# Optimization experiments

Hardware: AMD Instinct MI355X
Metric: run time of the kernel (lower is better)

## Reference

```python
"""Two layers of a hybrid decoder trunk with parallel head groups (Hymba-style).

Each layer applies sandwich-normalised sub-layers:
  x = x + RMSNorm_post(W_out [mLSTM | sliding-window GQA with sinks | differential attention](RMSNorm_pre(x) W_in))
  x = x + RMSNorm_post(squared-ReLU MLP(RMSNorm_pre(x)))
One combined input projection W_in supplies the columns of all three head groups.
Every mixer is causal.

Input  x: (BATCH, SEQ, D_MODEL) float32
Output  : (BATCH, SEQ, D_MODEL)
"""
import math
import jax, jax.numpy as jnp
from jax import lax

D_MODEL = 1024
BATCH = 8
SEQ = 8192
DEPTH = 2

HEAD_DIM = 64
M_HEADS = 4
M_DIM = 64
CONV_WIDTH = 4
CHUNK = 128
S_HEADS = 8
S_KV_HEADS = 2
WINDOW = 128
D_HEADS = 4
D_QK = 32
D_V = 64
Q_BLOCK = 128
ROPE_THETA = 10000.0
D_FF = 4 * D_MODEL
EPS = 1e-6

M_WIDTH = M_HEADS * M_DIM
S_WIDTH = S_HEADS * HEAD_DIM
S_KV_WIDTH = S_KV_HEADS * HEAD_DIM
D_QK_WIDTH = D_HEADS * 2 * D_QK
D_WIDTH = D_HEADS * D_V
MIX_WIDTH = M_WIDTH + S_WIDTH + D_WIDTH
SPLIT_SIZES = (M_WIDTH, M_WIDTH, M_WIDTH, M_WIDTH, M_HEADS, M_HEADS,
               S_WIDTH, S_KV_WIDTH, S_KV_WIDTH,
               D_QK_WIDTH, D_QK_WIDTH, D_WIDTH)
IN_WIDTH = sum(SPLIT_SIZES)


def rms_norm(x, g):
    xf = x.astype(jnp.float32)
    y = xf * lax.rsqrt(jnp.mean(xf * xf, axis=-1, keepdims=True) + EPS)
    return (y * g.astype(jnp.float32)).astype(x.dtype)


def rope(x, pos):
    d = x.shape[-1]
    half = d // 2
    inv = ROPE_THETA ** (-jnp.arange(half, dtype=jnp.float32) * 2.0 / d)
    ang = pos.astype(jnp.float32)[:, None] * inv[None, :]
    cos = jnp.cos(ang)[None, :, None, :]
    sin = jnp.sin(ang)[None, :, None, :]
    xf = x.astype(jnp.float32)
    x1, x2 = xf[..., :half], xf[..., half:]
    return jnp.concatenate([x1 * cos - x2 * sin, x2 * cos + x1 * sin], axis=-1).astype(x.dtype)


def split_columns(z):
    parts = []
    start = 0
    for size in SPLIT_SIZES:
        parts.append(z[..., start:start + size])
        start += size
    return parts


def causal_conv(x, w, b):
    K = w.shape[0]
    S = x.shape[1]
    xp = jnp.pad(x, ((0, 0), (K - 1, 0), (0, 0)))
    y = xp[:, 0:S, :] * w[0]
    for j in range(1, K):
        y = y + xp[:, j:j + S, :] * w[j]
    return y + b


def mlstm_chunkwise(q, k, v, i_pre, f_pre):
    """Stabilised mLSTM, chunkwise-parallel. q,k,v: (B,S,H,D); i_pre,f_pre: (B,S,H).
    C_t = f_t C_{t-1} + i_t v_t k_t^T, n_t = f_t n_{t-1} + i_t k_t,
    h~_t = C_t q_t / max(|n_t . q_t|, 1), i_t = exp(i_pre), f_t = sigmoid(f_pre).
    Returns h~: (B,S,H,D) float32."""
    B, S, H, D = q.shape
    L = CHUNK
    nC = S // L
    qf = q.astype(jnp.float32)
    kf = k.astype(jnp.float32) * (D ** -0.5)
    vf = v.astype(jnp.float32)
    logf = jax.nn.log_sigmoid(f_pre.astype(jnp.float32))
    ig = i_pre.astype(jnp.float32)

    def to_chunks(a):
        a = a.reshape((B, nC, L, H) + a.shape[3:])
        return jnp.moveaxis(a, (1, 3), (0, 2))

    causal = jnp.tril(jnp.ones((L, L), dtype=bool))

    def step(carry, xs):
        C, n, m = carry
        qc, kc, vc, ic, fc = xs
        b = jnp.cumsum(fc, axis=-1)
        dmat = b[..., :, None] - b[..., None, :] + ic[..., None, :]
        dmat = jnp.where(causal, dmat, -jnp.inf)
        inter = b + m[..., None]
        m_t = jnp.maximum(inter, jnp.max(dmat, axis=-1))
        w_intra = jnp.exp(dmat - m_t[..., None])
        sc = jnp.einsum('bhtd,bhsd->bhts', qc, kc) * w_intra
        a_inter = jnp.exp(inter - m_t)
        num = (a_inter[..., None] * jnp.einsum('bhvk,bhtk->bhtv', C, qc)
               + jnp.einsum('bhts,bhsv->bhtv', sc, vc))
        den = a_inter * jnp.einsum('bhk,bhtk->bht', n, qc) + jnp.sum(sc, axis=-1)
        h = num / jnp.maximum(jnp.abs(den), jnp.exp(-m_t))[..., None]
        b_last = b[..., -1]
        g = b_last[..., None] - b + ic
        m_new = jnp.maximum(b_last + m, jnp.max(g, axis=-1))
        w_state = jnp.exp(g - m_new[..., None])
        decay = jnp.exp(b_last + m - m_new)
        C_new = decay[..., None, None] * C + jnp.einsum('bhs,bhsv,bhsk->bhvk', w_state, vc, kc)
        n_new = decay[..., None] * n + jnp.einsum('bhs,bhsk->bhk', w_state, kc)
        return (C_new, n_new, m_new), h

    init = (jnp.zeros((B, H, D, D), jnp.float32),
            jnp.zeros((B, H, D), jnp.float32),
            jnp.zeros((B, H), jnp.float32))
    xs = (to_chunks(qf), to_chunks(kf), to_chunks(vf), to_chunks(ig), to_chunks(logf))
    _, h = lax.scan(step, init, xs)
    return jnp.moveaxis(h, (0, 2), (1, 3)).reshape(B, S, H, D)


def sliding_window_gqa(q, k, v, sinks):
    """Causal sliding-window GQA with per-head sink logits, banded blocks of WINDOW queries.
    q: (B,S,Hq,D), k,v: (B,S,Hkv,D), sinks: (Hq,). Key j visible to query t iff 0 <= t-j < WINDOW."""
    B, S, Hq, D = q.shape
    Hkv = k.shape[2]
    G = Hq // Hkv
    W = WINDOW
    nB = S // W
    qb = q.reshape(B, nB, W, Hkv, G, D)

    def band(a):
        ab = a.reshape(B, nB, W, Hkv, D)
        prev = jnp.pad(ab, ((0, 0), (1, 0), (0, 0), (0, 0), (0, 0)))[:, :-1]
        return jnp.concatenate([prev, ab], axis=2)

    kb, vb = band(k), band(v)
    s = jnp.einsum('bnqhgd,bnkhd->bnhgqk', qb, kb).astype(jnp.float32) * (D ** -0.5)
    qpos = jnp.arange(W)[:, None] + W
    kpos = jnp.arange(2 * W)[None, :]
    rel = qpos - kpos
    valid = (rel >= 0) & (rel < W)
    valid = valid[None] & ((jnp.arange(nB)[:, None, None] > 0) | (kpos[None] >= W))
    s = jnp.where(valid[None, :, None, None], s, -jnp.inf)
    sink = sinks.astype(jnp.float32).reshape(Hkv, G)[None, None, :, :, None]
    mx = jnp.maximum(jnp.max(s, axis=-1), sink)
    e = jnp.exp(s - mx[..., None])
    denom = jnp.sum(e, axis=-1) + jnp.exp(sink - mx)
    p = e / denom[..., None]
    o = jnp.einsum('bnhgqk,bnkhd->bnqhgd', p.astype(v.dtype), vb)
    return o.reshape(B, S, Hq, D)


def differential_attention(q, k, v, lam):
    """Causal differential attention over 128-query blocks.
    q,k: (B,S,H,2,Dqk), v: (B,S,H,Dv), lam: scalar. out = (softmax(q1k1) - lam softmax(q2k2)) v."""
    B, S, H, _, Dk = q.shape
    nQ = S // Q_BLOCK
    qb = jnp.moveaxis(q.reshape(B, nQ, Q_BLOCK, H, 2, Dk), 1, 0)
    kpos = jnp.arange(S)

    def block(args):
        qblk, i = args
        s = jnp.einsum('bqhmd,bkhmd->bhmqk', qblk, k).astype(jnp.float32) * (Dk ** -0.5)
        qpos = i * Q_BLOCK + jnp.arange(Q_BLOCK)
        s = jnp.where(kpos[None, :] <= qpos[:, None], s, -jnp.inf)
        p = jax.nn.softmax(s, axis=-1)
        a = p[:, :, 0] - lam * p[:, :, 1]
        return jnp.einsum('bhqk,bkhd->bqhd', a.astype(v.dtype), v)

    o = lax.map(block, (qb, jnp.arange(nQ)))
    return jnp.moveaxis(o, 0, 1).reshape(B, S, H, v.shape[-1])


def hybrid_layer(x, layer_idx, w_in, conv_w, conv_b, i_bias, f_bias, m_norm_g, sinks,
                 lam_q1, lam_k1, lam_q2, lam_k2, sub_g, w_out, w_up, w_down,
                 g_pre_mix, g_post_mix, g_pre_mlp, g_post_mlp):
    B, S, _ = x.shape
    pos = jnp.arange(S)
    h = rms_norm(x, g_pre_mix)
    z = h @ w_in
    mq, mk, mv, mo, mi, mf, sq, sk, sv, dq, dk, dv = split_columns(z)

    qk = jax.nn.silu(causal_conv(jnp.concatenate([mq, mk], axis=-1), conv_w, conv_b))
    m_q = qk[..., :M_WIDTH].reshape(B, S, M_HEADS, M_DIM)
    m_k = qk[..., M_WIDTH:].reshape(B, S, M_HEADS, M_DIM)
    m_v = mv.reshape(B, S, M_HEADS, M_DIM)
    h_m = mlstm_chunkwise(m_q, m_k, m_v, mi + i_bias, mf + f_bias)
    h_m = rms_norm(h_m, m_norm_g.reshape(M_HEADS, M_DIM)).reshape(B, S, M_WIDTH)
    out_m = (jax.nn.sigmoid(mo.astype(jnp.float32)) * h_m).astype(x.dtype)

    s_q = rope(sq.reshape(B, S, S_HEADS, HEAD_DIM), pos)
    s_k = rope(sk.reshape(B, S, S_KV_HEADS, HEAD_DIM), pos)
    s_v = sv.reshape(B, S, S_KV_HEADS, HEAD_DIM)
    out_s = sliding_window_gqa(s_q, s_k, s_v, sinks).reshape(B, S, S_WIDTH)

    d_q = rope(dq.reshape(B, S, D_HEADS * 2, D_QK), pos).reshape(B, S, D_HEADS, 2, D_QK)
    d_k = rope(dk.reshape(B, S, D_HEADS * 2, D_QK), pos).reshape(B, S, D_HEADS, 2, D_QK)
    d_v = dv.reshape(B, S, D_HEADS, D_V)
    lam_init = 0.8 - 0.6 * math.exp(-0.3 * layer_idx)
    lam = (jnp.exp(jnp.sum(lam_q1.astype(jnp.float32) * lam_k1.astype(jnp.float32)))
           - jnp.exp(jnp.sum(lam_q2.astype(jnp.float32) * lam_k2.astype(jnp.float32)))
           + lam_init)
    o_d = differential_attention(d_q, d_k, d_v, lam)
    out_d = (rms_norm(o_d, sub_g) * (1.0 - lam_init)).reshape(B, S, D_WIDTH).astype(x.dtype)

    mix = jnp.concatenate([out_m, out_s.astype(x.dtype), out_d], axis=-1) @ w_out
    x = x + rms_norm(mix, g_post_mix)

    h2 = rms_norm(x, g_pre_mlp)
    u = jnp.square(jax.nn.relu(h2 @ w_up))
    x = x + rms_norm(u @ w_down, g_post_mlp)
    return x


def setup_inputs(seed: int = 0) -> dict:
    key = jax.random.key(seed)
    ks = jax.random.split(key, 21)
    f32 = jnp.float32

    def nrm(k, shape, scale):
        return jax.random.normal(k, shape, f32) * scale

    def gain(k, shape):
        return 1.0 + 0.02 * jax.random.normal(k, shape, f32)

    return {
        'x': jax.random.normal(ks[0], (BATCH, SEQ, D_MODEL), f32),
        'w_in': nrm(ks[1], (DEPTH, D_MODEL, IN_WIDTH), D_MODEL ** -0.5),
        'conv_w': nrm(ks[2], (DEPTH, CONV_WIDTH, 2 * M_WIDTH), CONV_WIDTH ** -0.5),
        'conv_b': nrm(ks[3], (DEPTH, 2 * M_WIDTH), 0.01),
        'i_bias': nrm(ks[4], (DEPTH, M_HEADS), 0.1),
        'f_bias': 3.0 + nrm(ks[5], (DEPTH, M_HEADS), 0.5),
        'm_norm_g': gain(ks[6], (DEPTH, M_WIDTH)),
        'sinks': nrm(ks[7], (DEPTH, S_HEADS), 0.5),
        'lam_q1': nrm(ks[8], (DEPTH, D_QK), 0.1),
        'lam_k1': nrm(ks[9], (DEPTH, D_QK), 0.1),
        'lam_q2': nrm(ks[10], (DEPTH, D_QK), 0.1),
        'lam_k2': nrm(ks[11], (DEPTH, D_QK), 0.1),
        'sub_g': gain(ks[12], (DEPTH, D_V)),
        'w_out': nrm(ks[13], (DEPTH, MIX_WIDTH, D_MODEL), MIX_WIDTH ** -0.5),
        'w_up': nrm(ks[14], (DEPTH, D_MODEL, D_FF), D_MODEL ** -0.5),
        'w_down': nrm(ks[15], (DEPTH, D_FF, D_MODEL), D_FF ** -0.5),
        'g_pre_mix': gain(ks[16], (DEPTH, D_MODEL)),
        'g_post_mix': gain(ks[17], (DEPTH, D_MODEL)),
        'g_pre_mlp': gain(ks[18], (DEPTH, D_MODEL)),
        'g_post_mlp': gain(ks[19], (DEPTH, D_MODEL)),
    }


def reference(x, w_in, conv_w, conv_b, i_bias, f_bias, m_norm_g, sinks,
              lam_q1, lam_k1, lam_q2, lam_k2, sub_g, w_out, w_up, w_down,
              g_pre_mix, g_post_mix, g_pre_mlp, g_post_mlp):
    for l in range(DEPTH):
        x = hybrid_layer(x, l, w_in[l], conv_w[l], conv_b[l], i_bias[l], f_bias[l],
                         m_norm_g[l], sinks[l], lam_q1[l], lam_k1[l], lam_q2[l], lam_k2[l],
                         sub_g[l], w_out[l], w_up[l], w_down[l],
                         g_pre_mix[l], g_post_mix[l], g_pre_mlp[l], g_post_mlp[l])
    return x
```

## Files before the change

kernel.hip:

```cpp
#include <hip/hip_runtime.h>
#include <hip/hip_cooperative_groups.h>
#include <cstdio>
#include <cstdint>
namespace cg = cooperative_groups;

#ifndef PH_MASK
#define PH_MASK 0x3ff
#endif
#ifndef REP_MASK
#define REP_MASK 0
#endif
#ifndef ONE_LAUNCH
#define ONE_LAUNCH 1
#endif

#define LAS __attribute__((address_space(3)))
typedef unsigned short bf16_t;
typedef short bf16x8 __attribute__((ext_vector_type(8)));
typedef short s16x4 __attribute__((ext_vector_type(4)));
typedef float f32x4 __attribute__((ext_vector_type(4)));
typedef float f32x2 __attribute__((ext_vector_type(2)));
typedef float f32x16 __attribute__((ext_vector_type(16)));
typedef unsigned u32x4 __attribute__((ext_vector_type(4)));
typedef unsigned u32x2 __attribute__((ext_vector_type(2)));
// ... 27 lines not shown
constexpr int LDS_BYTES = 147456;

struct Params {
    const float* in[20];
    float* out;
    unsigned char* ws;
    int ph_lo, ph_hi;
};

__device__ __forceinline__ unsigned pk2(float lo, float hi) { f32x2 v = {lo, hi}; bf16x2_t b = __builtin_convertvector(v, bf16x2_t); return __builtin_bit_cast(unsigned, b); }
__device__ __forceinline__ bf16_t f2bf(float f) { return (bf16_t)(pk2(f, 0.f) & 0xffffu); }
__device__ __forceinline__ float bf2f(unsigned u16) { return __uint_as_float(u16 << 16); }
__device__ __forceinline__ float bflo(unsigned w) { return __uint_as_float(w << 16); }
__device__ __forceinline__ float bfhi(unsigned w) { return __uint_as_float(w & 0xffff0000u); }
__device__ __forceinline__ int crow(int i, int h) { return (i & 3) + 8 * (i >> 2) + 4 * h; }
__device__ __forceinline__ float wave_sum(float v) {
#pragma unroll
    for (int o = 1; o < 64; o <<= 1) v += __shfl_xor(v, o);
    return v;
}
__device__ __forceinline__ float swap_add(float v) { auto rr = __builtin_amdgcn_permlane32_swap(__float_as_uint(v), __float_as_uint(v), false, false); return __uint_as_float(rr[0]) + __uint_as_float(rr[1]); }
__device__ __forceinline__ float swap_max(float v) { auto rr = __builtin_amdgcn_permlane32_swap(__float_as_uint(v), __float_as_uint(v), false, false); return fmaxf(__uint_as_float(rr[0]), __uint_as_float(rr[1])); }
#define MFMA32(a, b, c) __builtin_amdgcn_mfma_f32_32x32x16_bf16((a), (b), (c), 0, 0, 0)
__device__ __forceinline__ bf16x8 pack8(const f32x16& x, int s) {
    u32x4 p; p.x = pk2(x[8 * s], x[8 * s + 1]); p.y = pk2(x[8 * s + 2], x[8 * s + 3]); p.z = pk2(x[8 * s + 4], x[8 * s + 5]); p.w = pk2(x[8 * s + 6], x[8 * s + 7]);
    return __builtin_bit_cast(bf16x8, p);
}
__device__ __forceinline__ bf16x8 lds16(lds_t p) { return *(const LAS bf16x8*)p; }
__device__ __forceinline__ bf16x8 lds8x2(lds_t p0, lds_t p1) { s16x4 a = *(const LAS s16x4*)p0, b = *(const LAS s16x4*)p1; return __builtin_shufflevector(a, b, 0, 1, 2, 3, 4, 5, 6, 7); }
__device__ __forceinline__ float sigmoidf_(float x) { return 1.f / (1.f + __expf(-x)); }
__device__ __forceinline__ float logsigmoidf_(float x) { return fminf(x, 0.f) - log1pf(__expf(-fabsf(x))); }

__device__ __forceinline__ int otid() { int t = threadIdx.x; asm volatile("" : "+v"(t)); return t; }
template <class T> __device__ __forceinline__ T* optr(T* p) { asm volatile("" : "+s"(p)); return p; }
namespace pg8 {
constexpr int BM = 256, BK = 64, HALF = 128, HTB = HALF * BK * 2, STAGE_BYTES = 8 * HTB, NXCD = 8, WGM = 8;
__host__ __device__ __forceinline__ int lds_byte(int r, int c) { const int st = (r >> 4) * 2 + (c >> 5), rr = r & 15, cc = c & 31, ob = rr * 64 + cc * 2; return st * 1024 + (ob ^ (((ob >> 9) & 1) << 5)); }
__host__ __device__ __forceinline__ void stage_rc(int b, int& R, int& C) { const int st = b / 1024, sb = b % 1024, swz = sb ^ (((sb >> 9) & 1) << 5); R = (st >> 1) * 16 + swz / 64; C = (st & 1) * 32 + (swz % 64) / 2; }
__host__ __device__ __forceinline__ int perm32(int rho) { const int n = rho >> 4, i = rho & 15; return 8 * (i >> 2) + 4 * n + (i & 3); }
struct Unit { int pm, pn; };
struct Gemm { const bf16_t* A; const bf16_t* Bt; int M, N, K; };
struct StaticOrder {
    int nM, nN, nwg, G, c;
    __host__ __device__ void init(int M, int N, int G_, int c_) { nM = M / BM; nN = N / BM; nwg = nM * nN; G = G_; c = c_; }
    __host__ __device__ bool next(int i, Unit& u) const {
        const long L = (long)i * G + c; if (L >= nwg) return false;
        int wgid = (int)L; { const int q = nwg / NXCD, r = nwg % NXCD, xcd = wgid % NXCD, off = wgid / NXCD; wgid = (xcd < r ? xcd * (q + 1) : r * (q + 1) + (xcd - r) * q) + off; }
        const int nig = WGM * nN, gid = wgid / nig, fm = gid * WGM, gsz = (nM - fm) < WGM ? (nM - fm) : WGM;
        u.pm = fm + ((wgid % nig) % gsz); u.pn = (wgid % nig) / gsz; return true;
    }
    __device__ __forceinline__ void a_ready(const Unit&) const {}
    __device__ __forceinline__ void done(const Unit&) const {}
};

template <int ACT> struct EpiRow {
    static constexpr bool PERM = true, AFTER_DRAIN = false;
    bf16_t* O; int ldc; const float* rs;
    __device__ __forceinline__ void operator()(const f32x4 (&acc)[2][2][4][2], const Unit& u, int wr, int wc, int fr, int fq) const {
        const int row0 = u.pm * BM + wr * 64 + fr, col0 = u.pn * BM + wc * 32 + 8 * fq;
#pragma unroll
        for (int ai = 0; ai < 2; ++ai)
#pragma unroll
            for (int m = 0; m < 4; ++m) { const int row = row0 + ai * HALF + m * 16; const float s = rs ? rs[row] : 1.f; bf16_t* rowp = O + (size_t)row * ldc + col0;
#pragma unroll
                for (int bj = 0; bj < 2; ++bj) { f32x4 v0 = acc[ai][bj][m][0] * s, v1 = acc[ai][bj][m][1] * s;
                    if (ACT == 1) {
#pragma unroll
// ... 192 lines not shown
#pragma unroll
    for (int j = 0; j < 4; ++j) o8[64 * j] = (u32x2){pk2(v[j].x, v[j].y), pk2(v[j].z, v[j].w)};
    if (lane == 0) *rs = 1.f / sqrtf(s * (1.f / DM) + EPS);
}
__device__ __forceinline__ void prologue(const Params& P, lds_t lds, int G) {
    const int tid = otid(), lane = tid & 63, wave = tid >> 6; unsigned char* const ws_ = optr(P.ws);
    LAS float* scr = (LAS float*)(lds + wave * 16384);
    const int gw = blockIdx.x * NWAVES + wave, NGW = G * NWAVES;
    constexpr int I_IN = (DM / 64) * (ZP / 32), I_OUT = (DM / 64) * (DM / 32), I_UP = (DM / 64) * (FF / 32), I_DN = (FF / 64) * (DM / 32), I_L = I_IN + I_OUT + I_UP + I_DN;
    for (int it = gw; it < 2 * I_L; it += NGW) {
        const int l = it / I_L; int r = it % I_L;
        unsigned char* wb = ws_ + WS_W + (size_t)l * W_LAYER;
        if (r < I_IN) { transpose_item<true>(P.in[1] + (size_t)l * DM * INW, DM, INW, ZP, P.in[16] + l * DM, (bf16_t*)(wb + W_IN), scr, r, lane); continue; } r -= I_IN;
        if (r < I_OUT) { transpose_item<false>(P.in[13] + (size_t)l * DM * DM, DM, DM, DM, nullptr, (bf16_t*)(wb + W_OUT), scr, r, lane); continue; } r -= I_OUT;
        if (r < I_UP) { transpose_item<false>(P.in[14] + (size_t)l * DM * FF, DM, FF, FF, P.in[18] + l * DM, (bf16_t*)(wb + W_UP), scr, r, lane); continue; } r -= I_UP;
        transpose_item<false>(P.in[15] + (size_t)l * FF * DM, FF, DM, DM, nullptr, (bf16_t*)(wb + W_DOWN), scr, r, lane);
    }
    f32x2* rope = (f32x2*)(ws_ + WS_ROPE);
    for (int e = blockIdx.x * NTHREADS + tid; e < SEQ * 32; e += G * NTHREADS) {
        const int pos = e >> 5, i = e & 31;
        const float inv = (float)exp(-(double)i * (9.210340371976184 / 32.0));
        const float ang = (float)pos * inv;
        float c, s; sincos_red((double)ang, c, s);
        rope[e] = (f32x2){c, s};
    }
    bf16_t* XB = (bf16_t*)(ws_ + WS_XB); float* RS = (float*)(ws_ + WS_RS);
    for (int m = gw; m < NTOK; m += NGW) row_to_bf16(P.in[0] + (size_t)m * DM, XB + (size_t)m * DM, RS + m, lane);
}

__device__ __forceinline__ void resid_pass(const Params& P, const float* gpost, bool last, int G) {
    const int tid = otid(), lane = tid & 63, wave = tid >> 6; unsigned char* const ws_ = optr(P.ws);
    const int gw = blockIdx.x * NWAVES + wave, NGW = G * NWAVES;
    const bf16_t* MIX = (const bf16_t*)(ws_ + WS_MIX); bf16_t* XB = (bf16_t*)(ws_ + WS_XB); float* RS = (float*)(ws_ + WS_RS);
    f32x4 gv[4];
#pragma unroll
    for (int j = 0; j < 4; ++j) gv[j] = ((const f32x4*)gpost)[lane + 64 * j];
    for (int m = gw; m < NTOK; m += NGW) {
        const u32x2* mr = (const u32x2*)(MIX + (size_t)m * DM) + lane;
        u32x2* xr = (u32x2*)(XB + (size_t)m * DM) + lane;
        f32x4 mv[4], bv[4]; float s = 0.f;
#pragma unroll
        for (int j = 0; j < 4; ++j) { const u32x2 w = mr[64 * j]; mv[j] = (f32x4){bflo(w.x), bfhi(w.x), bflo(w.y), bfhi(w.y)}; const u32x2 xw = xr[64 * j]; bv[j] = (f32x4){bflo(xw.x), bfhi(xw.x), bflo(xw.y), bfhi(xw.y)};
            s += (mv[j].x * mv[j].x + mv[j].y * mv[j].y) + (mv[j].z * mv[j].z + mv[j].w * mv[j].w); }
        s = wave_sum(s);
        const float r = 1.f / sqrtf(s * (1.f / DM) + EPS);
        float s2 = 0.f;
#pragma unroll
        for (int j = 0; j < 4; ++j) { bv[j] = bv[j] + mv[j] * r * gv[j]; s2 += (bv[j].x * bv[j].x + bv[j].y * bv[j].y) + (bv[j].z * bv[j].z + bv[j].w * bv[j].w); }
        if (last) {
            f32x4* orow = (f32x4*)(P.out + (size_t)m * DM) + lane;
#pragma unroll
            for (int j = 0; j < 4; ++j) orow[64 * j] = bv[j];
        } else {
            s2 = wave_sum(s2);
#pragma unroll
            for (int j = 0; j < 4; ++j) xr[64 * j] = (u32x2){pk2(bv[j].x, bv[j].y), pk2(bv[j].z, bv[j].w)};
            if (lane == 0) RS[m] = 1.f / sqrtf(s2 * (1.f / DM) + EPS);
        }
    }
}

__device__ __forceinline__ void mlstm_gates(const bf16_t* Z, size_t t0, int hh, float ib, float fb, LAS float* bc, LAS float* ig, int tid) {
    if (tid < 64) {
        const int lane = tid;
        const bf16_t* g0 = Z + (t0 + 2 * lane) * ZP + ZC_G; const bf16_t* g1 = g0 + ZP;
        const float i0 = bf2f(g0[hh]) + ib, i1 = bf2f(g1[hh]) + ib;
        const float l0 = logsigmoidf_(bf2f(g0[4 + hh]) + fb), l1 = logsigmoidf_(bf2f(g1[4 + hh]) + fb);
        float x = l0 + l1;
#pragma unroll
        for (int o = 1; o < 64; o <<= 1) { const float t = __shfl_up(x, o); if (lane >= o) x += t; }
        bc[2 * lane] = x - l1; bc[2 * lane + 1] = x; ig[2 * lane] = i0; ig[2 * lane + 1] = i1;
    }
}
__device__ __forceinline__ void conv8(const bf16_t* zp, int tseq, const float* cw, const float* cb, int ch, float scale, float (&y)[8]) {
    const f32x4 b0 = *(const f32x4*)(cb + ch), b1 = *(const f32x4*)(cb + ch + 4);
    y[0] = b0[0]; y[1] = b0[1]; y[2] = b0[2]; y[3] = b0[3]; y[4] = b1[0]; y[5] = b1[1]; y[6] = b1[2]; y[7] = b1[3];
#pragma unroll
    for (int j = 0; j < 4; ++j) {
        if (tseq - 3 + j >= 0) {
            const u32x4 w = *(const u32x4*)(zp - (size_t)(3 - j) * ZP);
            const f32x4 c0 = *(const f32x4*)(cw + j * 512 + ch), c1 = *(const f32x4*)(cw + j * 512 + ch + 4);
            y[0] += bflo(w.x) * c0[0]; y[1] += bfhi(w.x) * c0[1]; y[2] += bflo(w.y) * c0[2]; y[3] += bfhi(w.y) * c0[3];
            y[4] += bflo(w.z) * c1[0]; y[5] += bfhi(w.z) * c1[1]; y[6] += bflo(w.w) * c1[2]; y[7] += bfhi(w.w) * c1[3];
        }
    }
#pragma unroll
    for (int i = 0; i < 8; ++i) y[i] = y[i] * sigmoidf_(y[i]) * scale;
}
constexpr int TS128 = 264;
constexpr int RS64 = 144;
__device__ __forceinline__ void mlstm_a_item(const Params& P, int l, int item, lds_t lds) {
// ... 22 lines not shown
        for (int i = 0; i < 8; ++i) *(LAS bf16_t*)(VT + (8 * ch + i) * TS128 + s * 2) = f2bf(vv[i] * ws_);
    }
    __syncthreads();
    float* DC = (float*)(ws_ + WS_DC) + (size_t)item * 4096; float* DN = (float*)(ws_ + WS_DN) + (size_t)item * 64; float* DEC = (float*)(ws_ + WS_DEC);
    if (w < 4) {
        const int vt = w >> 1, kt = w & 1;
        f32x16 acc = {};
#pragma unroll
        for (int ks = 0; ks < 8; ++ks) {
            const bf16x8 a = lds16(VT + (32 * vt + r) * TS128 + (16 * ks + 8 * h) * 2);
            const bf16x8 bb = lds16(KT + (32 * kt + r) * TS128 + (16 * ks + 8 * h) * 2);
            acc = MFMA32(a, bb, acc);
        }
#pragma unroll
        for (int i = 0; i < 16; ++i) DC[(32 * vt + crow(i, h)) * 64 + 32 * kt + r] = acc[i];
    } else if (w == 4) {
        float sum = 0.f;
#pragma unroll 4
        for (int s8 = 0; s8 < 16; ++s8) {
            const u32x4 kw = *(const LAS u32x4*)(KT + lane * TS128 + s8 * 16);
            const f32x4 w0 = *(const LAS f32x4*)(wst + 8 * s8), w1 = *(const LAS f32x4*)(wst + 8 * s8 + 4);
            sum += bflo(kw.x) * w0[0] + bfhi(kw.x) * w0[1] + bflo(kw.y) * w0[2] + bfhi(kw.y) * w0[3] + bflo(kw.z) * w1[0] + bfhi(kw.z) * w1[1] + bflo(kw.w) * w1[2] + bfhi(kw.w) * w1[3];
        }
        DN[lane] = sum;
    } else if (w == 5 && lane == 0) DEC[item] = __expf(blast);
    __syncthreads();
}
__device__ __forceinline__ void mlstm_scan(const Params& P, int G) {
    unsigned char* const ws_ = optr(P.ws); const int tid = otid();
    const float* DC = (const float*)(ws_ + WS_DC); const float* DN = (const float*)(ws_ + WS_DN); const float* DEC = (const float*)(ws_ + WS_DEC);
    bf16_t* CS = (bf16_t*)(ws_ + WS_CS); float* NS = (float*)(ws_ + WS_NS);
    for (int ch = blockIdx.x * NTHREADS + tid; ch < 32 * 4160; ch += G * NTHREADS) {
        const int seq = ch / 4160, e = ch % 4160;
        float st = 0.f;
        if (e < 4096) {
#pragma unroll 8
            for (int c = 0; c < 64; ++c) { const int it = seq * 64 + c; CS[(size_t)it * 4096 + e] = f2bf(st); st = DEC[it] * st + DC[(size_t)it * 4096 + e]; }
        } else {
            const int k = e - 4096;
#pragma unroll 8
            for (int c = 0; c < 64; ++c) { const int it = seq * 64 + c; NS[it * 64 + k] = st; st = DEC[it] * st + DN[it * 64 + k]; }
        }
    }
}
__device__ __forceinline__ void mlstm_c_item(const Params& P, int l, int item, lds_t lds) {
    const int tid = otid(), lane = tid & 63, w = tid >> 6, r = lane & 31, h = lane >> 5; unsigned char* const ws_ = optr(P.ws);
    const int c = item & 63, hh = (item >> 6) & 3, b = item >> 8;
    const size_t t0 = (size_t)b * SEQ + (size_t)c * 128;
    const bf16_t* Z = (const bf16_t*)(ws_ + WS_ZB);
    const float* cw = P.in[2] + l * 4 * 512; const float* cb = P.in[3] + l * 512;
    lds_t Qs = lds, Ks = Qs + 128 * RS64, VT = Ks + 128 * RS64, Cs = VT + 64 * TS128, Hs = Cs + 64 * RS64;
    LAS float* bc = (LAS float*)(Hs + 128 * RS64); LAS float* ig = bc + 128; LAS float* ns = ig + 128;
    mlstm_gates(Z, t0, hh, P.in[4][l * 4 + hh], P.in[5][l * 4 + hh], bc, ig, tid);
#pragma unroll
    for (int q = 0; q < 2; ++q) {
        const int e = tid + q * 512, s = e >> 3, ch = e & 7;
        float y[8];
        conv8(Z + (t0 + s) * ZP + ZC_MQ + hh * 64 + 8 * ch, c * 128 + s, cw, cb, hh * 64 + 8 * ch, 1.f, y);
        *(LAS u32x4*)(Qs + s * RS64 + ch * 16) = (u32x4){pk2(y[0], y[1]), pk2(y[2], y[3]), pk2(y[4], y[5]), pk2(y[6], y[7])};
        conv8(Z + (t0 + s) * ZP + ZC_MK + hh * 64 + 8 * ch, c * 128 + s, cw, cb, 256 + hh * 64 + 8 * ch, 0.125f, y);
        *(LAS u32x4*)(Ks + s * RS64 + ch * 16) = (u32x4){pk2(y[0], y[1]), pk2(y[2], y[3]), pk2(y[4], y[5]), pk2(y[6], y[7])};
        const u32x4 vw = *(const u32x4*)(Z + (t0 + s) * ZP + ZC_MV + hh * 64 + 8 * ch);
        const unsigned vv[4] = {vw.x, vw.y, vw.z, vw.w};
#pragma unroll
        for (int i = 0; i < 4; ++i) { *(LAS bf16_t*)(VT + (8 * ch + 2 * i) * TS128 + s * 2) = (bf16_t)(vv[i] & 0xffffu); *(LAS bf16_t*)(VT + (8 * ch + 2 * i + 1) * TS128 + s * 2) = (bf16_t)(vv[i] >> 16); }
    }
    { const int v = tid >> 3, ch = tid & 7; *(LAS u32x4*)(Cs + v * RS64 + ch * 16) = *(const u32x4*)((const bf16_t*)(ws_ + WS_CS) + (size_t)item * 4096 + v * 64 + ch * 8); }
    if (tid < 64) ns[tid] = ((const float*)(ws_ + WS_NS))[item * 64 + tid];
    __syncthreads();
    if (w < 4) {
        const int tt = w, tl = 32 * tt + r;
        bf16x8 qf[4];
#pragma unroll
        for (int ks = 0; ks < 4; ++ks) qf[ks] = lds16(Qs + tl * RS64 + (16 * ks + 8 * h) * 2);
// ... 105 lines not shown
        for (int k5 = 0; k5 < 5; ++k5)
#pragma unroll
            for (int i = 0; i < 16; ++i) { S[k5][i] = __expf(S[k5][i] - mx); sum += S[k5][i]; }
        sum = swap_add(sum) + __expf(sink - mx);
        const float inv = 1.f / sum;
        f32x16 O[2] = {};
#pragma unroll
        for (int k5 = 0; k5 < 5; ++k5) {
            const int kt = qt + k5;
#pragma unroll
            for (int i = 0; i < 16; ++i) S[k5][i] *= inv;
#pragma unroll
            for (int s2 = 0; s2 < 2; ++s2) { const bf16x8 pf = pack8(S[k5], s2);
#pragma unroll
                for (int dt = 0; dt < 2; ++dt) { lds_t vp = VT + (32 * dt + r) * TS256 + (32 * kt + 16 * s2 + 4 * h) * 2; O[dt] = MFMA32(lds8x2(vp, vp + 16), pf, O[dt]); } }
        }
#pragma unroll
        for (int dt = 0; dt < 2; ++dt)
#pragma unroll
            for (int i = 0; i < 16; ++i) *(LAS bf16_t*)(Ow + r * RS64 + (32 * dt + crow(i, h)) * 2) = f2bf(O[dt][i]);
        asm volatile("s_waitcnt lgkmcnt(0)" ::: "memory");
#pragma unroll
        for (int it = 0; it < 4; ++it) { const int row = it * 8 + (lane >> 3), ch = lane & 7; const u32x4 v = *(const LAS u32x4*)(Ow + row * RS64 + ch * 16);
            *(u32x4*)(CAT + (t0 + 32 * qt + row) * DM + 256 + hg * 64 + 8 * ch) = v; }
        asm volatile("s_waitcnt lgkmcnt(0)" ::: "memory");
    }
    __syncthreads();
}

typedef short v4i16_t __attribute__((ext_vector_type(4)));
__device__ __forceinline__ s16x4 vtr(lds_t p) { return __builtin_bit_cast(s16x4, __builtin_amdgcn_ds_read_tr16_b64_v4i16((LAS v4i16_t*)p)); }
constexpr int DKS = 144, DVS = 192;
constexpr int DK_BYTES = 64 * DKS, DV_BYTES = 64 * DVS, DBUF = DK_BYTES + DV_BYTES;
__device__ __forceinline__ void diff_item(const Params& P, int l, int seq, int qb, lds_t lds, float lam, float oscale) {
    const int tid = otid(), lane = tid & 63, w = tid >> 6, r = lane & 31, h = lane >> 5; unsigned char* const ws_ = optr(P.ws);
    const int b = seq >> 2, hd = seq & 3;
    const size_t row0 = (size_t)b * SEQ;
    const bf16_t* Z = (const bf16_t*)(ws_ + WS_ZB);
    const int qrow = qb * 256 + w * 32 + r, wmin = qb * 256 + w * 32;
    const bf16_t* qp = Z + (row0 + qrow) * ZP + ZC_DQ + hd * 64;
    bf16x8 qf[2][2];
#pragma unroll
    for (int m = 0; m < 2; ++m)
#pragma unroll
        for (int ks = 0; ks < 2; ++ks) qf[m][ks] = *(const bf16x8*)(qp + 32 * m + 16 * ks + 8 * h);
    f32x16 O[2][2] = {};
    f32x16 negm[2] = {};
    float mx[2] = {0.f, 0.f}, ls[2] = {0.f, 0.f};
    const int NT = 4 * qb + 4;
    const int skey = tid >> 3, sch = tid & 7;
    const bf16_t* kg = Z + (row0 + skey) * ZP + ZC_DK + hd * 64 + 8 * sch; const bf16_t* vg = Z + (row0 + skey) * ZP + ZC_DV + hd * 64 + 8 * sch;
    lds_t Os = lds + 2 * DBUF;
    u32x4 kreg = *(const u32x4*)kg, vreg = *(const u32x4*)vg;
    const int soffk = skey * DKS + sch * 16, soffv = DK_BYTES + skey * DVS + sch * 16;
    const int koff = r * DKS + 16 * h, voff = DK_BYTES + (((lane & 15) >> 2) + 4 * h) * DVS + (16 * ((lane >> 4) & 1) + 4 * (lane & 3)) * 2;
    *(LAS u32x4*)(lds + soffk) = kreg; *(LAS u32x4*)(lds + soffv) = vreg;
    __syncthreads();
    for (int kt = 0; kt < NT; ++kt) {
        if (kt + 1 < NT) { kreg = *(const u32x4*)(kg + (size_t)(kt + 1) * 64 * ZP); vreg = *(const u32x4*)(vg + (size_t)(kt + 1) * 64 * ZP); }
        if (64 * kt <= wmin + 31) {
            lds_t Tb = lds + (kt & 1) * DBUF;
            const bool needmask = (64 * kt + 63 > wmin);
            bf16x8 pf[2][2][2];
#pragma unroll
            for (int m = 0; m < 2; ++m) {
                f32x16 S0 = negm[m], S1 = negm[m];
#pragma unroll
                for (int ks = 0; ks < 2; ++ks) { S0 = MFMA32(lds16(Tb + koff + (32 * m + 16 * ks) * 2), qf[m][ks], S0); S1 = MFMA32(lds16(Tb + koff + 32 * DKS + (32 * m + 16 * ks) * 2), qf[m][ks], S1); }
                if (needmask) {
#pragma unroll
                    for (int i = 0; i < 16; ++i) { const int key = 64 * kt + crow(i, h); if (key > qrow) S0[i] = -1e30f; if (key + 32 > qrow) S1[i] = -1e30f; }
                }
                float ta = fmaxf(fmaxf(S0[0], S0[1]), S1[0]), tb = fmaxf(fmaxf(S0[2], S0[3]), S1[1]); ta = fmaxf(fmaxf(ta, S1[2]), S1[3]);
#pragma unroll
                for (int i = 4; i < 16; i += 4) { ta = fmaxf(fmaxf(ta, S0[i]), S0[i + 1]); tb = fmaxf(fmaxf(tb, S0[i + 2]), S0[i + 3]); ta = fmaxf(fmaxf(ta, S1[i]), S1[i + 1]); tb = fmaxf(fmaxf(tb, S1[i + 2]), S1[i + 3]); }
                const float tm = swap_max(fmaxf(ta, tb));
                if (kt == 0 || __any(tm > 8.f)) {
                    const float dl = (kt == 0) ? tm : fmaxf(tm, 0.f);
                    mx[m] += dl;
                    const float alpha = (kt == 0) ? 1.f : __builtin_amdgcn_exp2f(-dl);
                    ls[m] *= alpha;
#pragma unroll
                    for (int i = 0; i < 16; ++i) { S0[i] -= dl; S1[i] -= dl; O[m][0][i] *= alpha; O[m][1][i] *= alpha; negm[m][i] = -mx[m]; }
                }
                float sa = 0.f, sb = 0.f;
#pragma unroll
                for (int i = 0; i < 16; ++i) { S0[i] = __builtin_amdgcn_exp2f(S0[i]); S1[i] = __builtin_amdgcn_exp2f(S1[i]); sa += S0[i]; sb += S1[i]; }
                ls[m] += sa + sb;
                pf[m][0][0] = pack8(S0, 0); pf[m][0][1] = pack8(S0, 1); pf[m][1][0] = pack8(S1, 0); pf[m][1][1] = pack8(S1, 1);
            }
#pragma unroll
            for (int dt = 0; dt < 2; ++dt)
#pragma unroll
                for (int kh = 0; kh < 2; ++kh)
#pragma unroll
                    for (int s2 = 0; s2 < 2; ++s2) { lds_t vp = Tb + voff + (32 * kh + 16 * s2) * DVS + 64 * dt; const s16x4 lo = vtr(vp), hi = vtr(vp + 8 * DVS);
                        const bf16x8 vf = __builtin_shufflevector(lo, hi, 0, 1, 2, 3, 4, 5, 6, 7);
                        O[0][dt] = MFMA32(vf, pf[0][kh][s2], O[0][dt]); O[1][dt] = MFMA32(vf, pf[1][kh][s2], O[1][dt]); }
        }
        if (kt + 1 < NT) { lds_t Nb = lds + ((kt + 1) & 1) * DBUF; *(LAS u32x4*)(Nb + soffk) = kreg; *(LAS u32x4*)(Nb + soffv) = vreg; }
        __syncthreads();
    }
    const float i1 = 1.f / swap_add(ls[0]), i2 = lam / swap_add(ls[1]);
    float ss = 0.f;
#pragma unroll
    for (int dt = 0; dt < 2; ++dt)
#pragma unroll
        for (int i = 0; i < 16; ++i) { const float o = O[0][dt][i] * i1 - O[1][dt][i] * i2; O[0][dt][i] = o; ss += o * o; }
    ss = swap_add(ss);
    const float rn = oscale / sqrtf(ss * (1.f / 64.f) + EPS);
    lds_t Ow = Os + w * 32 * RS64;
#pragma unroll
    for (int dt = 0; dt < 2; ++dt)
#pragma unroll
        for (int i = 0; i < 16; ++i) *(LAS bf16_t*)(Ow + r * RS64 + (32 * dt + crow(i, h)) * 2) = f2bf(O[0][dt][i] * rn);
    asm volatile("s_waitcnt lgkmcnt(0)" ::: "memory");
    bf16_t* CAT = (bf16_t*)(ws_ + WS_CAT);
    const float* sg = P.in[12] + l * 64;
#pragma unroll
    for (int it = 0; it < 4; ++it) { const int row = it * 8 + (lane >> 3), ch = lane & 7; const u32x4 v = *(const LAS u32x4*)(Ow + row * RS64 + ch * 16);
        const f32x4 g0 = *(const f32x4*)(sg + 8 * ch), g1 = *(const f32x4*)(sg + 8 * ch + 4);
        u32x4 o; o.x = pk2(bflo(v.x) * g0[0], bfhi(v.x) * g0[1]); o.y = pk2(bflo(v.y) * g0[2], bfhi(v.y) * g0[3]); o.z = pk2(bflo(v.z) * g1[0], bfhi(v.z) * g1[1]); o.w = pk2(bflo(v.w) * g1[2], bfhi(v.w) * g1[3]);
        *(u32x4*)(CAT + (row0 + wmin + row) * DM + 768 + hd * 64 + 8 * ch) = o; }
    __syncthreads();
}

constexpr int N_PHASES = 19;
__global__ void __launch_bounds__(NTHREADS, 2) hybrid_fwd(Params P) {
    extern __shared__ __attribute__((aligned(16))) unsigned char lds_raw[];
    lds_t lds = (lds_t)lds_raw;
    cg::grid_group grid = cg::this_grid();
    const int G = gridDim.x, lo = P.ph_lo, hi = P.ph_hi;
    int ph = 0;
#define PHASE_BEGIN(k) if (((PH_MASK >> (k)) & 1) && lo <= ph && ph < hi) { for (int rep_ = 0; rep_ <= ((REP_MASK >> (k)) & 1); ++rep_) { if (rep_) grid.sync();
#define PHASE_END   } if (ph + 1 < hi) grid.sync(); } ++ph;
    PHASE_BEGIN(0) prologue(P, lds, G); PHASE_END
    for (int l = 0; l < 2; ++l) {
        unsigned char* wb = P.ws + WS_W + (size_t)l * W_LAYER;
        bf16_t* XB = (bf16_t*)(P.ws + WS_XB); float* RS = (float*)(P.ws + WS_RS);
        PHASE_BEGIN(1) {
            pg8::Gemm g{XB, (const bf16_t*)(wb + W_IN), NTOK, ZP, DM}; pg8::StaticOrder S; S.init(NTOK, ZP, G, (int)blockIdx.x);
            pg8::EpiInProj E{(bf16_t*)(P.ws + WS_ZB), RS, (const f32x2*)(P.ws + WS_ROPE)};
            pg8::gemm_phase<pg8::EpiInProj, pg8::StaticOrder, true, true>(lds, g, S, E);
        } PHASE_END
        PHASE_BEGIN(2) {
            for (int it = blockIdx.x; it < 2048; it += G) mlstm_a_item(P, l, it, lds);
            for (int it = blockIdx.x; it < 1024; it += G) swa_item(P, l, it, lds);
        } PHASE_END
        PHASE_BEGIN(3) {
            mlstm_scan(P, G);
            float d1 = 0.f, d2 = 0.f;
            for (int i = 0; i < 32; ++i) { d1 += P.in[8][l * 32 + i] * P.in[9][l * 32 + i]; d2 += P.in[10][l * 32 + i] * P.in[11][l * 32 + i]; }
            const float lam_init = 0.8f - 0.6f * expf(-0.3f * (float)l);
            const float lam = expf(d1) - expf(d2) + lam_init;
            for (int vg = blockIdx.x; vg < 256; vg += G) {
                const int seq = vg >> 3, j = vg & 7;
                diff_item(P, l, seq, 31 - j, lds, lam, 1.f - lam_init);
                diff_item(P, l, seq, 16 + j, lds, lam, 1.f - lam_init);
// ... 57 lines not shown
```

Baseline: 5.702 ms.

## Software-pipeline differential attention with triple buffering and widen residual and scan loads

The differential-attention inner loop is restructured into a triple-buffered K/V pipeline. The QK product for the second map is interleaved with the softmax of the first, and the running-max subtraction is folded into an extra rank-1 MFMA. Separately, the residual pass now uses 16-byte loads and processes two rows per iteration, and the chunk-state scan batches 16 loads before its dependent recurrence. The optr helper is also rewritten to add an opaque zero offset. Together these aim to hide LDS and global latency and overlap MFMA with exponential math, at the cost of more LDS and registers and a rounded (bf16) running max.

```diff
diff --git a/kernel.hip b/kernel.hip
--- a/kernel.hip
+++ b/kernel.hip
@@ -83,7 +83,8 @@
 __device__ __forceinline__ float logsigmoidf_(float x) { return fminf(x, 0.f) - log1pf(__expf(-fabsf(x))); }
 
 __device__ __forceinline__ int otid() { int t = threadIdx.x; asm volatile("" : "+v"(t)); return t; }
-template <class T> __device__ __forceinline__ T* optr(T* p) { asm volatile("" : "+s"(p)); return p; }
+__device__ __forceinline__ size_t ozero() { unsigned z = 0; asm volatile("" : "+s"(z)); return (size_t)z; }
+template <class T> __device__ __forceinline__ T* optr(T* p) { return p + ozero(); }
 namespace pg8 {
 constexpr int BM = 256, BK = 64, HALF = 128, HTB = HALF * BK * 2, STAGE_BYTES = 8 * HTB, NXCD = 8, WGM = 8;
 __host__ __device__ __forceinline__ int lds_byte(int r, int c) { const int st = (r >> 4) * 2 + (c >> 5), rr = r & 15, cc = c & 31, ob = rr * 64 + cc * 2; return st * 1024 + (ob ^ (((ob >> 9) & 1) << 5)); }
@@ -342,31 +343,41 @@
     const int tid = otid(), lane = tid & 63, wave = tid >> 6; unsigned char* const ws_ = optr(P.ws);
     const int gw = blockIdx.x * NWAVES + wave, NGW = G * NWAVES;
     const bf16_t* MIX = (const bf16_t*)(ws_ + WS_MIX); bf16_t* XB = (bf16_t*)(ws_ + WS_XB); float* RS = (float*)(ws_ + WS_RS);
-    f32x4 gv[4];
-#pragma unroll
-    for (int j = 0; j < 4; ++j) gv[j] = ((const f32x4*)gpost)[lane + 64 * j];
-    for (int m = gw; m < NTOK; m += NGW) {
-        const u32x2* mr = (const u32x2*)(MIX + (size_t)m * DM) + lane;
-        u32x2* xr = (u32x2*)(XB + (size_t)m * DM) + lane;
-        f32x4 mv[4], bv[4]; float s = 0.f;
-#pragma unroll
-        for (int j = 0; j < 4; ++j) { const u32x2 w = mr[64 * j]; mv[j] = (f32x4){bflo(w.x), bfhi(w.x), bflo(w.y), bfhi(w.y)}; const u32x2 xw = xr[64 * j]; bv[j] = (f32x4){bflo(xw.x), bfhi(xw.x), bflo(xw.y), bfhi(xw.y)};
-            s += (mv[j].x * mv[j].x + mv[j].y * mv[j].y) + (mv[j].z * mv[j].z + mv[j].w * mv[j].w); }
-        s = wave_sum(s);
-        const float r = 1.f / sqrtf(s * (1.f / DM) + EPS);
-        float s2 = 0.f;
-#pragma unroll
-        for (int j = 0; j < 4; ++j) { bv[j] = bv[j] + mv[j] * r * gv[j]; s2 += (bv[j].x * bv[j].x + bv[j].y * bv[j].y) + (bv[j].z * bv[j].z + bv[j].w * bv[j].w); }
-        if (last) {
-            f32x4* orow = (f32x4*)(P.out + (size_t)m * DM) + lane;
-#pragma unroll
-            for (int j = 0; j < 4; ++j) orow[64 * j] = bv[j];
-        } else {
-            s2 = wave_sum(s2);
-#pragma unroll
-            for (int j = 0; j < 4; ++j) xr[64 * j] = (u32x2){pk2(bv[j].x, bv[j].y), pk2(bv[j].z, bv[j].w)};
-            if (lane == 0) RS[m] = 1.f / sqrtf(s2 * (1.f / DM) + EPS);
-        }
+    f32x4 gv[2][2];
+#pragma unroll
+    for (int j = 0; j < 2; ++j) { gv[j][0] = *(const f32x4*)(gpost + 512 * j + 8 * lane); gv[j][1] = *(const f32x4*)(gpost + 512 * j + 8 * lane + 4); }
+    for (int m0 = gw; m0 < NTOK; m0 += 2 * NGW) {
+        u32x4 mw[2][2], xw[2][2];
+#pragma unroll
+        for (int q = 0; q < 2; ++q) { const int m = m0 + q * NGW; if (m < NTOK) {
+#pragma unroll
+            for (int j = 0; j < 2; ++j) { mw[q][j] = *(const u32x4*)(MIX + (size_t)m * DM + 512 * j + 8 * lane); xw[q][j] = *(const u32x4*)(XB + (size_t)m * DM + 512 * j + 8 * lane); } } }
+#pragma unroll
+        for (int q = 0; q < 2; ++q) { const int m = m0 + q * NGW; if (m < NTOK) {
+            f32x4 mv[2][2], bv[2][2]; float s = 0.f;
+#pragma unroll
+            for (int j = 0; j < 2; ++j) { const u32x4 w = mw[q][j], x = xw[q][j];
+                mv[j][0] = (f32x4){bflo(w.x), bfhi(w.x), bflo(w.y), bfhi(w.y)}; mv[j][1] = (f32x4){bflo(w.z), bfhi(w.z), bflo(w.w), bfhi(w.w)};
+                bv[j][0] = (f32x4){bflo(x.x), bfhi(x.x), bflo(x.y), bfhi(x.y)}; bv[j][1] = (f32x4){bflo(x.z), bfhi(x.z), bflo(x.w), bfhi(x.w)};
+#pragma unroll
+                for (int k = 0; k < 2; ++k) s += (mv[j][k].x * mv[j][k].x + mv[j][k].y * mv[j][k].y) + (mv[j][k].z * mv[j][k].z + mv[j][k].w * mv[j][k].w); }
+            s = wave_sum(s);
+            const float r = 1.f / sqrtf(s * (1.f / DM) + EPS);
+            float s2 = 0.f;
+#pragma unroll
+            for (int j = 0; j < 2; ++j)
+#pragma unroll
+                for (int k = 0; k < 2; ++k) { bv[j][k] = bv[j][k] + mv[j][k] * r * gv[j][k]; s2 += (bv[j][k].x * bv[j][k].x + bv[j][k].y * bv[j][k].y) + (bv[j][k].z * bv[j][k].z + bv[j][k].w * bv[j][k].w); }
+            if (last) {
+#pragma unroll
+                for (int j = 0; j < 2; ++j) { f32x4* o = (f32x4*)(P.out + (size_t)m * DM + 512 * j + 8 * lane); o[0] = bv[j][0]; o[1] = bv[j][1]; }
+            } else {
+                s2 = wave_sum(s2);
+#pragma unroll
+                for (int j = 0; j < 2; ++j) *(u32x4*)(XB + (size_t)m * DM + 512 * j + 8 * lane) = (u32x4){pk2(bv[j][0].x, bv[j][0].y), pk2(bv[j][0].z, bv[j][0].w), pk2(bv[j][1].x, bv[j][1].y), pk2(bv[j][1].z, bv[j][1].w)};
+                if (lane == 0) RS[m] = 1.f / sqrtf(s2 * (1.f / DM) + EPS);
+            }
+        } }
     }
 }
 
@@ -455,14 +466,14 @@
     bf16_t* CS = (bf16_t*)(ws_ + WS_CS); float* NS = (float*)(ws_ + WS_NS);
     for (int ch = blockIdx.x * NTHREADS + tid; ch < 32 * 4160; ch += G * NTHREADS) {
         const int seq = ch / 4160, e = ch % 4160;
+        const bool isc = e < 4096; const int k = e - 4096;
         float st = 0.f;
-        if (e < 4096) {
-#pragma unroll 8
-            for (int c = 0; c < 64; ++c) { const int it = seq * 64 + c; CS[(size_t)it * 4096 + e] = f2bf(st); st = DEC[it] * st + DC[(size_t)it * 4096 + e]; }
-        } else {
-            const int k = e - 4096;
-#pragma unroll 8
-            for (int c = 0; c < 64; ++c) { const int it = seq * 64 + c; NS[it * 64 + k] = st; st = DEC[it] * st + DN[it * 64 + k]; }
+        for (int c0 = 0; c0 < 64; c0 += 16) {
+            float dv[16], de[16];
+#pragma unroll
+            for (int j = 0; j < 16; ++j) { const int it = seq * 64 + c0 + j; de[j] = DEC[it]; dv[j] = isc ? DC[(size_t)it * 4096 + e] : DN[it * 64 + k]; }
+#pragma unroll
+            for (int j = 0; j < 16; ++j) { const int it = seq * 64 + c0 + j; if (isc) CS[(size_t)it * 4096 + e] = f2bf(st); else NS[it * 64 + k] = st; st = de[j] * st + dv[j]; }
         }
     }
 }
@@ -634,6 +645,39 @@
 __device__ __forceinline__ s16x4 vtr(lds_t p) { return __builtin_bit_cast(s16x4, __builtin_amdgcn_ds_read_tr16_b64_v4i16((LAS v4i16_t*)p)); }
 constexpr int DKS = 144, DVS = 192;
 constexpr int DK_BYTES = 64 * DKS, DV_BYTES = 64 * DVS, DBUF = DK_BYTES + DV_BYTES;
+__device__ __forceinline__ void dsoftmax(f32x16& S0, f32x16& S1, unsigned& qxw, f32x16& Oa, f32x16& Ob, float& mx, float& ls, bf16x8 (&pf)[2][2], bool first, bool needmask, int kbase, int qrow, int h) {
+    if (needmask) {
+#pragma unroll
+        for (int i = 0; i < 16; ++i) { const int key = kbase + crow(i, h); if (key > qrow) S0[i] = -1e30f; if (key + 32 > qrow) S1[i] = -1e30f; }
+    }
+    float ta = fmaxf(fmaxf(S0[0], S0[1]), S1[0]), tb = fmaxf(fmaxf(S0[2], S0[3]), S1[1]); ta = fmaxf(fmaxf(ta, S1[2]), S1[3]);
+#pragma unroll
+    for (int i = 4; i < 16; i += 4) { ta = fmaxf(fmaxf(ta, S0[i]), S0[i + 1]); tb = fmaxf(fmaxf(tb, S0[i + 2]), S0[i + 3]); ta = fmaxf(fmaxf(ta, S1[i]), S1[i + 1]); tb = fmaxf(fmaxf(tb, S1[i + 2]), S1[i + 3]); }
+    const float tm = swap_max(fmaxf(ta, tb));
+    if (first || __any(tm > 8.f)) {
+        const float mnew = bf2f(f2bf(mx + (first ? tm : fmaxf(tm, 0.f))));
+        const float dl = mnew - mx;
+        mx = mnew;
+        qxw = h ? 0u : (unsigned)f2bf(-mnew);
+        const float alpha = first ? 1.f : __builtin_amdgcn_exp2f(-dl);
+        ls *= alpha;
+#pragma unroll
+        for (int i = 0; i < 16; ++i) { S0[i] -= dl; S1[i] -= dl; Oa[i] *= alpha; Ob[i] *= alpha; }
+    }
+    float sa = 0.f, sb = 0.f;
+#pragma unroll
+    for (int i = 0; i < 16; ++i) { S0[i] = __builtin_amdgcn_exp2f(S0[i]); S1[i] = __builtin_amdgcn_exp2f(S1[i]); sa += S0[i]; asm("" : "+v"(sa)); sb += S1[i]; asm("" : "+v"(sb)); }
+    ls += sa + sb;
+    pf[0][0] = pack8(S0, 0); pf[0][1] = pack8(S0, 1); pf[1][0] = pack8(S1, 0); pf[1][1] = pack8(S1, 1);
+}
+__device__ __forceinline__ void dqk(f32x16& S0, f32x16& S1, unsigned qxw, lds_t kb, const bf16x8 (&q)[2], int h) {
+    const bf16x8 kones = __builtin_bit_cast(bf16x8, (u32x4){h ? 0u : 0x3f80u, 0u, 0u, 0u}), qx = __builtin_bit_cast(bf16x8, (u32x4){qxw, 0u, 0u, 0u});
+    S0 = (f32x16){}; S1 = (f32x16){};
+#pragma unroll
+    for (int ks = 0; ks < 2; ++ks) { S0 = MFMA32(lds16(kb + 32 * ks), q[ks], S0); S1 = MFMA32(lds16(kb + 32 * DKS + 32 * ks), q[ks], S1); }
+    S0 = MFMA32(kones, qx, S0); S1 = MFMA32(kones, qx, S1);
+}
+#define SBAR() __builtin_amdgcn_sched_barrier(0)
 __device__ __forceinline__ void diff_item(const Params& P, int l, int seq, int qb, lds_t lds, float lam, float oscale) {
     const int tid = otid(), lane = tid & 63, w = tid >> 6, r = lane & 31, h = lane >> 5; unsigned char* const ws_ = optr(P.ws);
     const int b = seq >> 2, hd = seq & 3;
@@ -647,61 +691,51 @@
 #pragma unroll
         for (int ks = 0; ks < 2; ++ks) qf[m][ks] = *(const bf16x8*)(qp + 32 * m + 16 * ks + 8 * h);
     f32x16 O[2][2] = {};
-    f32x16 negm[2] = {};
+    unsigned qxw[2] = {0u, 0u};
     float mx[2] = {0.f, 0.f}, ls[2] = {0.f, 0.f};
-    const int NT = 4 * qb + 4;
+    const int NT = 4 * qb + 4, Tw = 4 * qb + (w >> 1) + 1;
     const int skey = tid >> 3, sch = tid & 7;
     const bf16_t* kg = Z + (row0 + skey) * ZP + ZC_DK + hd * 64 + 8 * sch; const bf16_t* vg = Z + (row0 + skey) * ZP + ZC_DV + hd * 64 + 8 * sch;
-    lds_t Os = lds + 2 * DBUF;
-    u32x4 kreg = *(const u32x4*)kg, vreg = *(const u32x4*)vg;
+    lds_t Os = lds + 3 * DBUF;
     const int soffk = skey * DKS + sch * 16, soffv = DK_BYTES + skey * DVS + sch * 16;
     const int koff = r * DKS + 16 * h, voff = DK_BYTES + (((lane & 15) >> 2) + 4 * h) * DVS + (16 * ((lane >> 4) & 1) + 4 * (lane & 3)) * 2;
+    u32x4 kreg = *(const u32x4*)kg, vreg = *(const u32x4*)vg;
     *(LAS u32x4*)(lds + soffk) = kreg; *(LAS u32x4*)(lds + soffv) = vreg;
-    __syncthreads();
-    for (int kt = 0; kt < NT; ++kt) {
-        if (kt + 1 < NT) { kreg = *(const u32x4*)(kg + (size_t)(kt + 1) * 64 * ZP); vreg = *(const u32x4*)(vg + (size_t)(kt + 1) * 64 * ZP); }
-        if (64 * kt <= wmin + 31) {
-            lds_t Tb = lds + (kt & 1) * DBUF;
-            const bool needmask = (64 * kt + 63 > wmin);
-            bf16x8 pf[2][2][2];
-#pragma unroll
-            for (int m = 0; m < 2; ++m) {
-                f32x16 S0 = negm[m], S1 = negm[m];
-#pragma unroll
-                for (int ks = 0; ks < 2; ++ks) { S0 = MFMA32(lds16(Tb + koff + (32 * m + 16 * ks) * 2), qf[m][ks], S0); S1 = MFMA32(lds16(Tb + koff + 32 * DKS + (32 * m + 16 * ks) * 2), qf[m][ks], S1); }
-                if (needmask) {
-#pragma unroll
-                    for (int i = 0; i < 16; ++i) { const int key = 64 * kt + crow(i, h); if (key > qrow) S0[i] = -1e30f; if (key + 32 > qrow) S1[i] = -1e30f; }
+    kreg = *(const u32x4*)(kg + (size_t)64 * ZP); vreg = *(const u32x4*)(vg + (size_t)64 * ZP);
+    __syncthreads();
+    f32x16 S0a, S0b, S1a, S1b;
+    bf16x8 pf0[2][2], pf1[2][2];
+    dqk(S0a, S0b, qxw[0], lds + koff, qf[0], h);
+    int bc = 0, bn = DBUF;
+    for (int t = 0; t < NT; ++t) {
+        const bool act = t < Tw, needmask = (64 * t + 63 > wmin);
+        lds_t Tb = lds + bc, Tn = lds + bn;
+        SBAR();
+        if (act) {
+            dqk(S1a, S1b, qxw[1], Tb + koff + 64, qf[1], h);
+            dsoftmax(S0a, S0b, qxw[0], O[0][0], O[0][1], mx[0], ls[0], pf0, t == 0, needmask, 64 * t, qrow, h);
+        }
+        SBAR();
+        if (t + 1 < NT) { *(LAS u32x4*)(Tn + soffk) = kreg; *(LAS u32x4*)(Tn + soffv) = vreg; }
+        __syncthreads();
+        if (t + 2 < NT) { kreg = *(const u32x4*)(kg + (size_t)(t + 2) * 64 * ZP); vreg = *(const u32x4*)(vg + (size_t)(t + 2) * 64 * ZP); }
+        SBAR();
+        if (act) {
+            if (t + 1 < Tw) dqk(S0a, S0b, qxw[0], Tn + koff, qf[0], h);
+            dsoftmax(S1a, S1b, qxw[1], O[1][0], O[1][1], mx[1], ls[1], pf1, t == 0, needmask, 64 * t, qrow, h);
+            SBAR();
+#pragma unroll
+            for (int kh = 0; kh < 2; ++kh)
+#pragma unroll
+                for (int s2 = 0; s2 < 2; ++s2) {
+                    bf16x8 vf[2];
+#pragma unroll
+                    for (int dt = 0; dt < 2; ++dt) { lds_t vp = Tb + voff + (32 * kh + 16 * s2) * DVS + 64 * dt; const s16x4 lo = vtr(vp), hi = vtr(vp + 8 * DVS); vf[dt] = __builtin_shufflevector(lo, hi, 0, 1, 2, 3, 4, 5, 6, 7); }
+                    O[0][0] = MFMA32(vf[0], pf0[kh][s2], O[0][0]); O[0][1] = MFMA32(vf[1], pf0[kh][s2], O[0][1]);
+                    O[1][0] = MFMA32(vf[0], pf1[kh][s2], O[1][0]); O[1][1] = MFMA32(vf[1], pf1[kh][s2], O[1][1]);
                 }
-                float ta = fmaxf(fmaxf(S0[0], S0[1]), S1[0]), tb = fmaxf(fmaxf(S0[2], S0[3]), S1[1]); ta = fmaxf(fmaxf(ta, S1[2]), S1[3]);
-#pragma unroll
-                for (int i = 4; i < 16; i += 4) { ta = fmaxf(fmaxf(ta, S0[i]), S0[i + 1]); tb = fmaxf(fmaxf(tb, S0[i + 2]), S0[i + 3]); ta = fmaxf(fmaxf(ta, S1[i]), S1[i + 1]); tb = fmaxf(fmaxf(tb, S1[i + 2]), S1[i + 3]); }
-                const float tm = swap_max(fmaxf(ta, tb));
-                if (kt == 0 || __any(tm > 8.f)) {
-                    const float dl = (kt == 0) ? tm : fmaxf(tm, 0.f);
-                    mx[m] += dl;
-                    const float alpha = (kt == 0) ? 1.f : __builtin_amdgcn_exp2f(-dl);
-                    ls[m] *= alpha;
-#pragma unroll
-                    for (int i = 0; i < 16; ++i) { S0[i] -= dl; S1[i] -= dl; O[m][0][i] *= alpha; O[m][1][i] *= alpha; negm[m][i] = -mx[m]; }
-                }
-                float sa = 0.f, sb = 0.f;
-#pragma unroll
-                for (int i = 0; i < 16; ++i) { S0[i] = __builtin_amdgcn_exp2f(S0[i]); S1[i] = __builtin_amdgcn_exp2f(S1[i]); sa += S0[i]; sb += S1[i]; }
-                ls[m] += sa + sb;
-                pf[m][0][0] = pack8(S0, 0); pf[m][0][1] = pack8(S0, 1); pf[m][1][0] = pack8(S1, 0); pf[m][1][1] = pack8(S1, 1);
-            }
-#pragma unroll
-            for (int dt = 0; dt < 2; ++dt)
-#pragma unroll
-                for (int kh = 0; kh < 2; ++kh)
-#pragma unroll
-                    for (int s2 = 0; s2 < 2; ++s2) { lds_t vp = Tb + voff + (32 * kh + 16 * s2) * DVS + 64 * dt; const s16x4 lo = vtr(vp), hi = vtr(vp + 8 * DVS);
-                        const bf16x8 vf = __builtin_shufflevector(lo, hi, 0, 1, 2, 3, 4, 5, 6, 7);
-                        O[0][dt] = MFMA32(vf, pf[0][kh][s2], O[0][dt]); O[1][dt] = MFMA32(vf, pf[1][kh][s2], O[1][dt]); }
-        }
-        if (kt + 1 < NT) { lds_t Nb = lds + ((kt + 1) & 1) * DBUF; *(LAS u32x4*)(Nb + soffk) = kreg; *(LAS u32x4*)(Nb + soffv) = vreg; }
-        __syncthreads();
+        }
+        bc = bn; bn = (bn == 2 * DBUF) ? 0 : bn + DBUF;
     }
     const float i1 = 1.f / swap_add(ls[0]), i2 = lam / swap_add(ls[1]);
     float ss = 0.f;
@@ -726,6 +760,7 @@
         *(u32x4*)(CAT + (row0 + wmin + row) * DM + 768 + hd * 64 + 8 * ch) = o; }
     __syncthreads();
 }
+#undef SBAR
 
 constexpr int N_PHASES = 19;
 __global__ void __launch_bounds__(NTHREADS, 2) hybrid_fwd(Params P) {
```

Measured after the change: 5.624 ms. Within noise of the previous version (-1.4%).
